# Kernel tuning notes

Hardware: AMD Instinct MI355X
Metric: run time of the kernel (lower is better)

## Reference

```python
import math
import jax
import jax.numpy as jnp
from jax import lax

D_MODEL = 1024
BATCH = 16
SEQ = 2048
DEPTH = 4
DEC_BATCH = 128
DEC_SEQ = 8
PAST_LEN = 8192
PAGE_SIZE = 128

N_MIXERS = 3
N_RWKV = (DEPTH + 2) // 3
N_MLA = (DEPTH + 1) // 3
N_MAMBA = DEPTH // 3

RW_HEAD = 64
RW_HEADS = D_MODEL // RW_HEAD
RW_DECAY_LORA = 64
RW_AAA_LORA = 64
RW_MV_LORA = 32
RW_GATE_LORA = 160
RW_LNX_EPS = 64e-5

MLA_HEADS = 16
MLA_Q_LORA = 512
MLA_KV_LORA = 256
MLA_NOPE = 64
MLA_ROPE = 32
MLA_V = 64
MLA_SCALE = 1.0 / math.sqrt(MLA_NOPE + MLA_ROPE)
ROPE_THETA = 10000.0
Q_BLOCK = 128

MB_INNER = 2 * D_MODEL
MB_HEAD = 64
MB_HEADS = MB_INNER // MB_HEAD
MB_GROUPS = 4
MB_STATE = 128
MB_CONV = 4
MB_CONV_DIM = MB_INNER + 2 * MB_GROUPS * MB_STATE
MB_IN_DIM = MB_INNER + MB_CONV_DIM + MB_HEADS
MB_CHUNK = 128

FFN_HIDDEN = 4 * D_MODEL
NORM_EPS = 1e-6
F32 = jnp.float32


def rmsnorm(x, g):
    xf = x.astype(F32)
    y = xf * lax.rsqrt(jnp.mean(xf * xf, axis=-1, keepdims=True) + NORM_EPS)
    return (y * g.astype(F32)).astype(x.dtype)


def rope(x, pos):
    half = MLA_ROPE // 2
    inv = ROPE_THETA ** (-jnp.arange(half, dtype=F32) / half)
    ang = pos.astype(F32)[:, None] * inv[None, :]
    shape = (pos.shape[0],) + (1,) * (x.ndim - 3) + (half,)
    cos = jnp.cos(ang).reshape(shape).astype(x.dtype)
    sin = jnp.sin(ang).reshape(shape).astype(x.dtype)
    x1, x2 = x[..., :half], x[..., half:]
    return jnp.concatenate([x1 * cos - x2 * sin, x2 * cos + x1 * sin], axis=-1)


def sqrelu_ffn(x, w1, w2):
    return jnp.square(jax.nn.relu(x @ w1)) @ w2


def _wkv_step(S, inp):
    r_t, w_t, k_t, v_t, a_t, b_t = inp
    sa = jnp.einsum('bhij,bhj->bhi', S, a_t)
    S = S * w_t[:, :, None, :] + sa[..., None] * b_t[:, :, None, :] + v_t[..., None] * k_t[:, :, None, :]
    return S, jnp.einsum('bhij,bhj->bhi', S, r_t)


def rwkv_mix(x, shift, wkv, v_first, vres, mu, w_rkv, w0, w1, w2, a0, a1, a2,
             g1, g2, k_k, k_a, r_k, lnx_w, lnx_b, w_o):
    b, t, c = x.shape
    hd = (b, t, RW_HEADS, RW_HEAD)
    x_prev = jnp.concatenate([shift[:, None].astype(x.dtype), x[:, :-1]], axis=1)
    xm = x[None] + (x_prev - x)[None] * mu[:, None, None, :]
    rkv = jnp.einsum('pbtc,pcd->pbtd', xm[:3], w_rkv)
    r, k, v = rkv[0], rkv[1], rkv[2]
    w_log = -jax.nn.softplus(-(w0 + jnp.tanh(xm[3] @ w1) @ w2)) - 0.5
    decay = jnp.exp(-jnp.exp(w_log.astype(F32)))
    if vres is None:
        v_first = v
    else:
        v0, v1, v2 = vres
        v = v + (v_first - v) * jax.nn.sigmoid(v0 + (xm[2] @ v1) @ v2)
    a = jax.nn.sigmoid(a0 + (xm[4] @ a1) @ a2)
    g = jax.nn.sigmoid(xm[5] @ g1) @ g2
    kk = (k * k_k).reshape(hd).astype(F32)
    kk = kk / jnp.maximum(jnp.linalg.norm(kk, axis=-1, keepdims=True), 1e-12)
    k = k * (1.0 + (a - 1.0) * k_a)
    rh, kh, vh, ah = [z.reshape(hd).astype(F32) for z in (r, k, v, a)]
    seq = tuple(jnp.moveaxis(z, 1, 0) for z in (rh, decay.reshape(hd), kh, vh, -kk, kk * ah))
    S, y = lax.scan(_wkv_step, wkv.astype(F32), seq)
    y = jnp.moveaxis(y, 0, 1)
    mean = jnp.mean(y, axis=-1, keepdims=True)
    var = jnp.mean(jnp.square(y - mean), axis=-1, keepdims=True)
    y = (y - mean) * lax.rsqrt(var + RW_LNX_EPS) * lnx_w.reshape(RW_HEADS, RW_HEAD) \
        + lnx_b.reshape(RW_HEADS, RW_HEAD)
    y = y + jnp.sum(rh * kh * r_k, axis=-1, keepdims=True) * vh
    out = (y.reshape(b, t, c).astype(x.dtype) * g) @ w_o
    return out, S, x[:, -1], v_first


def mla_project(x, pos, w_in, q_norm, kv_norm, w_uq, qn_norm, qr_norm, kr_norm):
    h = x @ w_in
    q_a = h[..., :MLA_Q_LORA]
    c_raw = h[..., MLA_Q_LORA:MLA_Q_LORA + MLA_KV_LORA]
    kp_raw = h[..., MLA_Q_LORA + MLA_KV_LORA:]
    q = jnp.einsum('btl,lhd->bthd', rmsnorm(q_a, q_norm), w_uq)
    q_nope = rmsnorm(q[..., :MLA_NOPE], qn_norm)
    q_pe = rope(rmsnorm(q[..., MLA_NOPE:], qr_norm), pos)
    c = rmsnorm(c_raw, kv_norm)
    k_pe = rope(rmsnorm(kp_raw, kr_norm), pos)
    return q_nope, q_pe, c, k_pe


def mla_keys(c, w_uk, kn_norm):
    return rmsnorm(jnp.einsum('...r,rhd->...hd', c, w_uk), kn_norm)


def mla_attend(q_nope, q_pe, k_nope, k_pe, c, mask, w_uv):
    s = jnp.einsum('bqhd,bkhd->bhqk', q_nope, k_nope) + jnp.einsum('bqhd,bkd->bhqk', q_pe, k_pe)
    s = jnp.where(mask, s.astype(F32) * MLA_SCALE, -jnp.inf)
    p = jax.nn.softmax(s, axis=-1).astype(c.dtype)
    o_lat = jnp.einsum('bhqk,bkr->bqhr', p, c)
    return jnp.einsum('bqhr,rhd->bqhd', o_lat, w_uv)


def mla_prompt(x, w_in, q_norm, kv_norm, w_uq, w_uk, w_uv, qn_norm, qr_norm, kn_norm, kr_norm, w_o):
    b, t, _ = x.shape
    pos = jnp.arange(t)
    qn, qp, c, kp = mla_project(x, pos, w_in, q_norm, kv_norm, w_uq, qn_norm, qr_norm, kr_norm)
    kn = mla_keys(c, w_uk, kn_norm)
    nb = t // Q_BLOCK
    qn_b = jnp.swapaxes(qn.reshape(b, nb, Q_BLOCK, MLA_HEADS, MLA_NOPE), 0, 1)
    qp_b = jnp.swapaxes(qp.reshape(b, nb, Q_BLOCK, MLA_HEADS, MLA_ROPE), 0, 1)
    kpos = jnp.arange(t)

    def block(args):
        qn_i, qp_i, i = args
        qpos = i * Q_BLOCK + jnp.arange(Q_BLOCK)
        return mla_attend(qn_i, qp_i, kn, kp, c, kpos[None, :] <= qpos[:, None], w_uv)

    o = lax.map(block, (qn_b, qp_b, jnp.arange(nb)))
    o = jnp.swapaxes(o, 0, 1).reshape(b, t, MLA_HEADS * MLA_V)
    return o @ w_o, c, kp


def mla_sample(x, pool_c, pool_kp, page_table, w_in, q_norm, kv_norm, w_uq, w_uk, w_uv,
               qn_norm, qr_norm, kn_norm, kr_norm, w_o):
    b, t, _ = x.shape
    pos = PAST_LEN + jnp.arange(t)
    qn, qp, c, kp = mla_project(x, pos, w_in, q_norm, kv_norm, w_uq, qn_norm, qr_norm, kr_norm)
    n_past = page_table.shape[1] * PAGE_SIZE
    mask = jnp.concatenate([jnp.ones((t, n_past), bool), jnp.tril(jnp.ones((t, t), bool))], axis=1)

    def one_seq(args):
        pt, qn_s, qp_s, c_s, kp_s = args
        c_all = jnp.concatenate([pool_c[pt].reshape(n_past, MLA_KV_LORA), c_s.astype(pool_c.dtype)], axis=0)
        kp_all = jnp.concatenate([pool_kp[pt].reshape(n_past, MLA_ROPE), kp_s.astype(pool_kp.dtype)], axis=0)
        kn_all = mla_keys(c_all, w_uk, kn_norm)
        return mla_attend(qn_s[None], qp_s[None], kn_all[None], kp_all[None], c_all[None], mask, w_uv)[0]

    o = lax.map(one_seq, (page_table, qn, qp, c, kp))
    return o.reshape(b, t, MLA_HEADS * MLA_V) @ w_o, c, kp


def ssd_scan(xh, dt, A, Bm, Cm, h0, chunk):
    b, t = xh.shape[0], xh.shape[1]
    nc = t // chunk
    r = MB_HEADS // MB_GROUPS

    def to_chunks(z):
        return jnp.moveaxis(z.reshape((b, nc, chunk) + z.shape[2:]), 1, 0)

    xc = to_chunks(xh.astype(F32).reshape(b, t, MB_GROUPS, r, MB_HEAD))
    dtc = to_chunks(dt.astype(F32).reshape(b, t, MB_GROUPS, r))
    Bc = to_chunks(Bm.astype(F32))
    Cc = to_chunks(Cm.astype(F32))
    a_gr = A.reshape(MB_GROUPS, r)
    causal = jnp.tril(jnp.ones((chunk, chunk), bool))[None, :, :, None, None]

    def step(h, inp):
        x_q, dt_q, b_q, c_q = inp
        acum = jnp.cumsum(dt_q * a_gr, axis=1)
        seg = acum[:, :, None] - acum[:, None, :]
        lmat = jnp.exp(jnp.where(causal, seg, -jnp.inf))
        xdt = x_q * dt_q[..., None]
        cb = jnp.einsum('bign,bjgn->bijg', c_q, b_q)
        y = jnp.einsum('bijgr,bjgrp->bigrp', cb[..., None] * lmat, xdt)
        y = y + jnp.einsum('bign,bgrpn->bigrp', c_q, h) * jnp.exp(acum)[..., None]
        to_end = jnp.exp(acum[:, -1:] - acum)
        h = h * jnp.exp(acum[:, -1])[..., None, None] \
            + jnp.einsum('bjgn,bjgrp->bgrpn', b_q, xdt * to_end[..., None])
        return h, y

    h, ys = lax.scan(step, h0.astype(F32).reshape(b, MB_GROUPS, r, MB_HEAD, MB_STATE), (xc, dtc, Bc, Cc))
    y = jnp.moveaxis(ys, 0, 1).reshape(b, t, MB_HEADS, MB_HEAD)
    return y, h.reshape(b, MB_HEADS, MB_HEAD, MB_STATE)


def mamba_mix(x, conv_state, ssm_state, w_in, conv_w, conv_b, dt_bias, a_log, d_skip, norm_w, w_o):
    b, t, _ = x.shape
    zxbcdt = x @ w_in
    z = zxbcdt[..., :MB_INNER]
    xbc = zxbcdt[..., MB_INNER:MB_INNER + MB_CONV_DIM]
    dt_raw = zxbcdt[..., MB_INNER + MB_CONV_DIM:]
    xpad = jnp.concatenate([conv_state.astype(xbc.dtype), xbc], axis=1)
    conv = conv_b + sum(xpad[:, j:j + t] * conv_w[j] for j in range(MB_CONV))
    xbc = jax.nn.silu(conv)
    new_conv = xpad[:, t:]
    gn = MB_GROUPS * MB_STATE
    xs = xbc[..., :MB_INNER].reshape(b, t, MB_HEADS, MB_HEAD)
    Bm = xbc[..., MB_INNER:MB_INNER + gn].reshape(b, t, MB_GROUPS, MB_STATE)
    Cm = xbc[..., MB_INNER + gn:].reshape(b, t, MB_GROUPS, MB_STATE)
# ... rest of the reference not shown
```

## Files before the change

### kernel.hip

```cpp
#include <hip/hip_runtime.h>
#include <cstdio>
#include <math.h>
#include <stdint.h>
#include <stddef.h>
#ifdef CPU_EMU
#define DEV inline
#else
#define DEV __device__ __forceinline__
#endif

namespace cfg {
#ifdef CFG_SMALL
constexpr int D = 128, BATCH = 2, SEQ = 32, DEPTH = 4, DB = 3, DS = 8, PAST = 64, PAGE = 16;
constexpr int RW_DL = 16, RW_AL = 16, RW_VL = 8, RW_GL = 24;
constexpr int MH = 2, QL = 64, KVL = 32;
constexpr int MB_GROUPS = 2;
#else
constexpr int D = 1024, BATCH = 16, SEQ = 2048, DEPTH = 4, DB = 128, DS = 8, PAST = 8192, PAGE = 128;
constexpr int RW_DL = 64, RW_AL = 64, RW_VL = 32, RW_GL = 160;
constexpr int MH = 16, QL = 512, KVL = 256;
constexpr int MB_GROUPS = 4;
#endif
constexpr int N_RWKV = (DEPTH + 2) / 3, N_MLA = (DEPTH + 1) / 3, N_MAMBA = DEPTH / 3;
constexpr int RH = 64, RHEADS = D / RH;
// ... 731 lines not shown
    const int c = lane & 7;
#pragma unroll
    for (int j = 0; j < 4; ++j) { const int n = (lane >> 3) + 8 * j; const LDSP float* s = scr + (8 * c) * 33 + n;
        pg8::u32x4 o; o.x = pk2bf(s[0 * 33], s[1 * 33]); o.y = pk2bf(s[2 * 33], s[3 * 33]); o.z = pk2bf(s[4 * 33], s[5 * 33]); o.w = pk2bf(s[6 * 33], s[7 * 33]);
        *(pg8::u32x4*)(t.wt + (size_t)(t.n0 + n) * t.K + t.k0 + 8 * c) = o; }
    asm volatile("s_waitcnt lgkmcnt(0)" ::: "memory");
}
__device__ __forceinline__ void trj_run(LDSP const int* tab, int njobs, int total, LDSP float* scr, int gw, int ngw, int lane) {
    int j = 0; pg8::f32x4 va[8], vb[8]; TrCur ta, tb;
    int idx = gw;
    bool have = idx < total && trj_issue(tab, njobs, idx, j, va, ta, lane);
    while (have) {
        idx += ngw; const bool hb = idx < total && trj_issue(tab, njobs, idx, j, vb, tb, lane);
        trj_finish(va, ta, scr, lane);
        if (!hb) break;
        idx += ngw; have = idx < total && trj_issue(tab, njobs, idx, j, va, ta, lane);
        trj_finish(vb, tb, scr, lane);
    }
}
__device__ __forceinline__ pg8::f32x4 slab_sum(const float* __restrict__ slab, int ksplit, int m, int q, int lane) {
    using namespace cfg; const int rs = m - MP, pms = rs >> 8, row = rs & 255;
    const float* p = slab + ((size_t)((q * (MS / 256) + pms) * ksplit) * 256 + row) * 256 + 4 * lane;
    pg8::f32x4 s = {0.f, 0.f, 0.f, 0.f};
    for (int k = 0; k < ksplit; ++k) s = s + *(const pg8::f32x4*)(p + (size_t)k * 65536);
    return s;
}
__device__ __forceinline__ void norm_rows_bf16(float* __restrict__ x, const float* __restrict__ gain, bf16_t* xn, const float* __restrict__ slab, int ksplit, int gw, int ngw, int lane) {
    using namespace cfg;
    pg8::f32x4 gv[4];
#pragma unroll
    for (int j = 0; j < 4; ++j) gv[j] = *(const pg8::f32x4*)(gain + 4 * lane + 256 * j);
    for (int m = gw; m < MTOT; m += ngw) {
        float* xr = x + (size_t)m * D; pg8::f32x4 v[4]; float s = 0.f;
#pragma unroll
        for (int j = 0; j < 4; ++j) { v[j] = *(const pg8::f32x4*)(xr + 4 * lane + 256 * j);
            if (ksplit > 1 && m >= MP) { v[j] = v[j] + slab_sum(slab, ksplit, m, j, lane); *(pg8::f32x4*)(xr + 4 * lane + 256 * j) = v[j]; }
            s += (v[j][0] * v[j][0] + v[j][1] * v[j][1]) + (v[j][2] * v[j][2] + v[j][3] * v[j][3]); }
        const float rs = 1.0f / sqrtf(wave_sum64(s) * (1.0f / D) + NORM_EPS);
#pragma unroll
        for (int j = 0; j < 4; ++j) { pg8::u32x2 o; o.x = pk2bf(v[j][0] * rs * gv[j][0], v[j][1] * rs * gv[j][1]); o.y = pk2bf(v[j][2] * rs * gv[j][2], v[j][3] * rs * gv[j][3]);
            *(pg8::u32x2*)(xn + (size_t)m * D + 4 * lane + 256 * j) = o; }
    }
}

__device__ __forceinline__ void fold_sample_rows(float* __restrict__ x, const float* __restrict__ slab, int ksplit, int gw, int ngw, int lane) {
    using namespace cfg;
    for (int m = MP + gw; m < MTOT; m += ngw) {
#pragma unroll
        for (int j = 0; j < 4; ++j) { float* p = x + (size_t)m * D + 4 * lane + 256 * j; *(pg8::f32x4*)p = *(const pg8::f32x4*)p + slab_sum(slab, ksplit, m, j, lane); }
    }
}
struct FastMla {
    float* mh;
    bf16_t *qan, *cb, *kpb;
    bf16_t *qraw, *kvraw;
    bf16_t *qf, *knb, *aob, *vT, *qs;
    float *opart, *lpart;
    bf16_t *wint, *wuqt, *wukvt, *wot;
};
__device__ __forceinline__ void rope_cs(int pos, int i, float& cs, float& sn) {
    const float inv = exp2f(-(float)i * (13.287712379549449f / 16.0f));
    const float ang = (float)pos * inv, kq = rintf(ang * 0.15915494309189535f);
    float rr = fmaf(-kq, 6.28125f, ang); rr = fmaf(-kq, 1.9353071795864769e-3f, rr);
    cs = __cosf(rr); sn = __sinf(rr);
}
__device__ __forceinline__ float bf2f(unsigned short b) { return __uint_as_float(((unsigned)b) << 16); }
__device__ __forceinline__ void mla_norm1_fast(const Ctx& c, const FastMla& fm, int j, int gw, int ngw, int lane) {
    using namespace cfg;
    for (int m = gw; m < MTOT; m += ngw) {
        const float* h = fm.mh + (size_t)m * 1024;
        pg8::f32x4 qv[2]; float s = 0.f;
#pragma unroll
        for (int t = 0; t < 2; ++t) { qv[t] = *(const pg8::f32x4*)(h + 4 * lane + 256 * t); s += (qv[t][0] * qv[t][0] + qv[t][1] * qv[t][1]) + (qv[t][2] * qv[t][2] + qv[t][3] * qv[t][3]); }
        const float rq = 1.0f / sqrtf(wave_sum64(s) * (1.0f / QL) + NORM_EPS);
#pragma unroll
        for (int t = 0; t < 2; ++t) { const pg8::f32x4 g = *(const pg8::f32x4*)(c.in[I_QNORM] + j * QL + 4 * lane + 256 * t);
            pg8::u32x2 o; o.x = pk2bf(qv[t][0] * rq * g[0], qv[t][1] * rq * g[1]); o.y = pk2bf(qv[t][2] * rq * g[2], qv[t][3] * rq * g[3]);
            *(pg8::u32x2*)(fm.qan + (size_t)m * QL + 4 * lane + 256 * t) = o; }
        const pg8::f32x4 cv = *(const pg8::f32x4*)(h + QL + 4 * lane);
        const float rc = 1.0f / sqrtf(wave_sum64((cv[0] * cv[0] + cv[1] * cv[1]) + (cv[2] * cv[2] + cv[3] * cv[3])) * (1.0f / KVL) + NORM_EPS);
        const pg8::f32x4 gc = *(const pg8::f32x4*)(c.in[I_KVNORM] + j * KVL + 4 * lane);
        const pg8::f32x4 cn = {cv[0] * rc * gc[0], cv[1] * rc * gc[1], cv[2] * rc * gc[2], cv[3] * rc * gc[3]};
        float* co = m < MP ? c.out + O_CKVP + ((size_t)j * MP + m) * KVL : c.out + O_CKVS + ((size_t)j * MS + (m - MP)) * KVL;
        *(pg8::f32x4*)(co + 4 * lane) = cn; *(pg8::f32x4*)(c.c + (size_t)m * KVL + 4 * lane) = cn;
        { pg8::u32x2 o; o.x = pk2bf(cn[0], cn[1]); o.y = pk2bf(cn[2], cn[3]); *(pg8::u32x2*)(fm.cb + (size_t)m * KVL + 4 * lane) = o; }
        const float kv = lane < ROPE ? h[QL + KVL + lane] : 0.f;
        const float rk = 1.0f / sqrtf(wave_sum64(kv * kv) * (1.0f / ROPE) + NORM_EPS);
        const float kn = kv * rk * (lane < ROPE ? c.in[I_KRN][j * ROPE + lane] : 0.f);
        const float other = __shfl_xor(kn, 16);
        float cs, sn; rope_cs(row_pos(m), lane & 15, cs, sn);
        const float ro = lane < 16 ? kn * cs - other * sn : kn * cs + other * sn;
        if (lane < ROPE) {
            float* ko = m < MP ? c.out + O_KPEP + ((size_t)j * MP + m) * ROPE : c.out + O_KPES + ((size_t)j * MS + (m - MP)) * ROPE;
            ko[lane] = ro; c.kp[(size_t)m * ROPE + lane] = ro;
            fm.kpb[(size_t)m * ROPE + lane] = (bf16_t)(pk2bf(ro, 0.f) & 0xffffu);
        }
    }
}
__device__ __forceinline__ void mla_norm2_fast(const Ctx& c, const FastMla& fm, int j, int gw, int ngw, int lane) {
    using namespace cfg;
    const int hd = lane >> 2, qt = lane & 3;
    const float QSC = 0.10206207261596575f * 1.4426950408889634f;
    for (int m = gw; m < MTOT; m += ngw) {
        const bf16_t* qr = fm.qraw + (size_t)m * (MH * QD) + hd * QD;
        float v[16]; float s = 0.f;
        { const pg8::u32x4 a = *(const pg8::u32x4*)(qr + 16 * qt), b = *(const pg8::u32x4*)(qr + 16 * qt + 8); const unsigned w[8] = {a.x, a.y, a.z, a.w, b.x, b.y, b.z, b.w};
#pragma unroll
          for (int i = 0; i < 8; ++i) { v[2 * i] = __uint_as_float(w[i] << 16); v[2 * i + 1] = __uint_as_float(w[i] & 0xffff0000u); } }
#pragma unroll
        for (int i = 0; i < 16; ++i) s += v[i] * v[i];
        s += __shfl_xor(s, 1); s += __shfl_xor(s, 2);
        float rs = 1.0f / sqrtf(s * (1.0f / NOPE) + NORM_EPS);
        bf16_t* qo = fm.qf + (size_t)m * (MH * QD) + hd * QD; float* qo32 = c.q + (size_t)m * (MH * QD) + hd * QD;
        { unsigned w[8], w2[8];
#pragma unroll
          for (int i = 0; i < 8; ++i) { const float a = v[2 * i] * rs * c.in[I_QNN][j * NOPE + 16 * qt + 2 * i], b = v[2 * i + 1] * rs * c.in[I_QNN][j * NOPE + 16 * qt + 2 * i + 1];
              w[i] = pk2bf(a * QSC, b * QSC); qo32[16 * qt + 2 * i] = a; qo32[16 * qt + 2 * i + 1] = b;
              w2[i] = pk2bf(a * QSC * c.in[I_KNN][j * NOPE + 16 * qt + 2 * i], b * QSC * c.in[I_KNN][j * NOPE + 16 * qt + 2 * i + 1]); }
          *(pg8::u32x4*)(qo + 16 * qt) = (pg8::u32x4){w[0], w[1], w[2], w[3]}; *(pg8::u32x4*)(qo + 16 * qt + 8) = (pg8::u32x4){w[4], w[5], w[6], w[7]};
          if (m >= MP) { bf16_t* q2 = fm.qs + ((size_t)(((m - MP) >> 3) * MH + hd) * 6 + qt) * 128 + ((m - MP) & 7) * 8;
              *(pg8::u32x4*)(q2) = (pg8::u32x4){w2[0], w2[1], w2[4], w2[5]}; *(pg8::u32x4*)(q2 + 64) = (pg8::u32x4){w2[2], w2[3], w2[6], w2[7]}; } }
        float r8[8]; s = 0.f;
        { const pg8::u32x4 a = *(const pg8::u32x4*)(qr + NOPE + 8 * qt); const unsigned w[4] = {a.x, a.y, a.z, a.w};
#pragma unroll
          for (int i = 0; i < 4; ++i) { r8[2 * i] = __uint_as_float(w[i] << 16); r8[2 * i + 1] = __uint_as_float(w[i] & 0xffff0000u); } }
#pragma unroll
        for (int i = 0; i < 8; ++i) s += r8[i] * r8[i];
        s += __shfl_xor(s, 1); s += __shfl_xor(s, 2);
        rs = 1.0f / sqrtf(s * (1.0f / ROPE) + NORM_EPS);
        { unsigned w[4]; float o8[8];
#pragma unroll
          for (int i = 0; i < 8; ++i) { const float mine = r8[i] * rs * c.in[I_QRN][j * ROPE + 8 * qt + i]; const float oth = __shfl_xor(mine, 2);
              float cs, sn; rope_cs(row_pos(m), (8 * qt + i) & 15, cs, sn);
              o8[i] = qt < 2 ? mine * cs - oth * sn : mine * cs + oth * sn; qo32[NOPE + 8 * qt + i] = o8[i]; }
#pragma unroll
          for (int i = 0; i < 4; ++i) w[i] = pk2bf(o8[2 * i] * QSC, o8[2 * i + 1] * QSC);
          *(pg8::u32x4*)(qo + NOPE + 8 * qt) = (pg8::u32x4){w[0], w[1], w[2], w[3]};
          if (m >= MP) *(pg8::u32x4*)(fm.qs + ((size_t)(((m - MP) >> 3) * MH + hd) * 6 + 4 + (qt >> 1)) * 128 + (qt & 1) * 64 + ((m - MP) & 7) * 8) = (pg8::u32x4){w[0], w[1], w[2], w[3]}; }
        const bf16_t* kr = fm.kvraw + (size_t)m * 2048 + hd * NOPE; s = 0.f;
        { const pg8::u32x4 a = *(const pg8::u32x4*)(kr + 16 * qt), b = *(const pg8::u32x4*)(kr + 16 * qt + 8); const unsigned w[8] = {a.x, a.y, a.z, a.w, b.x, b.y, b.z, b.w};
#pragma unroll
          for (int i = 0; i < 8; ++i) { v[2 * i] = __uint_as_float(w[i] << 16); v[2 * i + 1] = __uint_as_float(w[i] & 0xffff0000u); } }
#pragma unroll
        for (int i = 0; i < 16; ++i) s += v[i] * v[i];
        s += __shfl_xor(s, 1); s += __shfl_xor(s, 2);
        rs = 1.0f / sqrtf(s * (1.0f / NOPE) + NORM_EPS);
        bf16_t* ko = fm.knb + (size_t)m * (MH * NOPE) + hd * NOPE;
        { unsigned w[8];
#pragma unroll
          for (int i = 0; i < 8; ++i) { const float a = v[2 * i] * rs * c.in[I_KNN][j * NOPE + 16 * qt + 2 * i], b = v[2 * i + 1] * rs * c.in[I_KNN][j * NOPE + 16 * qt + 2 * i + 1];
              w[i] = pk2bf(a, b); }
          *(pg8::u32x4*)(ko + 16 * qt) = (pg8::u32x4){w[0], w[1], w[2], w[3]}; *(pg8::u32x4*)(ko + 16 * qt + 8) = (pg8::u32x4){w[4], w[5], w[6], w[7]}; }
    }
}
__device__ __forceinline__ void cvt_f32_bf16(const float* __restrict__ s, bf16_t* d, size_t n, size_t gtid, size_t gsz) {
    for (size_t i = gtid * 4; i < n; i += gsz * 4) { const pg8::f32x4 v = *(const pg8::f32x4*)(s + i); pg8::u32x2 o; o.x = pk2bf(v[0], v[1]); o.y = pk2bf(v[2], v[3]); *(pg8::u32x2*)(d + i) = o; }
}
typedef float f32x16_t __attribute__((ext_vector_type(16)));
typedef pg8::bf16x8 bf16x8v;
constexpr int AT_KROW = 208, AT_VROW = 136, AT_KBUF = 64 * AT_KROW, AT_VBUF = 64 * AT_VROW, AT_LDS = 2 * AT_KBUF + 2 * AT_VBUF;
__device__ __forceinline__ void attn_prompt_fast(const bf16_t* __restrict__ qf, const bf16_t* __restrict__ knb, const bf16_t* __restrict__ kpb, const bf16_t* __restrict__ vT, bf16_t* aob, LDSP unsigned char* lds) {
    using namespace cfg;
    const int tid = (int)tid_now(), w = __builtin_amdgcn_readfirstlane(tid >> 6), lane = tid & 63, l31 = lane & 31, h5 = lane >> 5;
    for (int it = blockIdx.x; it < BATCH * MH * 4; it += gridDim.x) {
        const int bh = it >> 2, pr = it & 3, b = bh / MH, h = bh % MH;
        for (int half = 0; half < 2; ++half) {
            const int qb = half ? 7 - pr : pr, q0 = 256 * qb, nt = 4 * qb + 4;
            const int qg = q0 + 32 * w + l31;
            const size_t mrow = (size_t)b * SEQ + qg;
            bf16x8v qfr[6];
#pragma unroll
            for (int s = 0; s < 6; ++s) qfr[s] = *(const bf16x8v*)(qf + mrow * (MH * QD) + h * QD + 16 * s + 8 * h5);
            f32x16_t O[2];
#pragma unroll
            for (int db = 0; db < 2; ++db)
#pragma unroll
                for (int r = 0; r < 16; ++r) O[db][r] = 0.f;
            float mrun = -1e30f, lrun = 0.f;
            pg8::u32x4 rk, rp, rv;
            const int kkey = tid >> 3, kc8 = tid & 7, pkey = tid >> 2, pc4 = tid & 3;
#define AT_LOAD(t) do { const size_t mk = (size_t)b * SEQ + 64 * (t); \
                rk = *(const pg8::u32x4*)(knb + (mk + kkey) * (MH * NOPE) + h * NOPE + kc8 * 8); \
                if (tid < 256) rp = *(const pg8::u32x4*)(kpb + (mk + pkey) * ROPE + pc4 * 8); \
                rv = *(const pg8::u32x4*)(vT + (size_t)(h * VD + kkey) * MTOT + mk + kc8 * 8); } while (0)
#define AT_STORE(buf) do { LDSP unsigned char* kb_ = lds + (buf) * AT_KBUF; LDSP unsigned char* vb_ = lds + 2 * AT_KBUF + (buf) * AT_VBUF; \
                *(LDSP pg8::u32x4*)(kb_ + kkey * AT_KROW + kc8 * 16) = rk; \
                if (tid < 256) *(LDSP pg8::u32x4*)(kb_ + pkey * AT_KROW + 128 + pc4 * 16) = rp; \
                *(LDSP pg8::u32x2*)(vb_ + kkey * AT_VROW + kc8 * 16) = (pg8::u32x2){rv.x, rv.y}; *(LDSP pg8::u32x2*)(vb_ + kkey * AT_VROW + kc8 * 16 + 8) = (pg8::u32x2){rv.z, rv.w}; } while (0)
            AT_LOAD(0); AT_STORE(0);
            __syncthreads();
            for (int t = 0; t < nt; ++t) {
                if (t + 1 < nt) AT_LOAD(t + 1);
                if (64 * t <= q0 + 32 * w + 31) {
                    const LDSP unsigned char* kb_ = lds + (t & 1) * AT_KBUF; const LDSP unsigned char* vb_ = lds + 2 * AT_KBUF + (t & 1) * AT_VBUF;
                    f32x16_t S[2];
#pragma unroll
                    for (int kb = 0; kb < 2; ++kb)
#pragma unroll
                        for (int r = 0; r < 16; ++r) S[kb][r] = 0.f;
#pragma unroll
                    for (int s = 0; s < 6; ++s)
#pragma unroll
                        for (int kb = 0; kb < 2; ++kb) {
                            const bf16x8v a = *(const LDSP bf16x8v*)(kb_ + (32 * kb + l31) * AT_KROW + (16 * s + 8 * h5) * 2);
                            S[kb] = __builtin_amdgcn_mfma_f32_32x32x16_bf16(a, qfr[s], S[kb], 0, 0, 0);
                        }
                    if (64 * t + 63 > q0 + 32 * w) {
#pragma unroll
                        for (int kb = 0; kb < 2; ++kb)
#pragma unroll
                            for (int r = 0; r < 16; ++r) { const int key = 64 * t + 32 * kb + (r & 3) + 8 * (r >> 2) + 4 * h5; if (key > qg) S[kb][r] = -1e30f; }
                    }
                    float mt = -1e30f;
#pragma unroll
                    for (int kb = 0; kb < 2; ++kb)
#pragma unroll
                        for (int r = 0; r < 16; ++r) mt = fmaxf(mt, S[kb][r]);
// ... 175 lines not shown
        {
            int t_ = tid_; asm volatile("" : "+v"(t_));
            const char* wsrc = (const char*)(fm.wukvt + (size_t)rot * NOPE * KVL); const unsigned vo = (unsigned)t_ * 16u; LDSP unsigned char* wdst = lds + SD_WBUF + (t_ >> 5) * 1040 + (t_ & 31) * 16;
            pg8::u32x4 t0 = *(const pg8::u32x4*)(wsrc + vo), t1 = *(const pg8::u32x4*)(wsrc + 8192 + vo), t2 = *(const pg8::u32x4*)(wsrc + 16384 + vo), t3 = *(const pg8::u32x4*)(wsrc + 24576 + vo);
            *(LDSP pg8::u32x4*)(wdst) = t0; *(LDSP pg8::u32x4*)(wdst + 16640) = t1; *(LDSP pg8::u32x4*)(wdst + 512) = t2; *(LDSP pg8::u32x4*)(wdst + 17152) = t3;
#pragma unroll
            for (int k = 0; k < 4; ++k) wr[k] = *(const pg8::u32x4*)(wsrc + NOPE * KVL * 2 + k * 8192 + vo);
        }
        for (int pi = 0; pi < NPAGES / 2; ++pi) {
            const int pg = __builtin_amdgcn_readfirstlane(c.page_table[s * NPAGES + hf * (NPAGES / 2) + pi]);
            __syncthreads();
            { const char* src = (const char*)(ckv + (size_t)pg * PAGE * KVL); int tid = tid_; asm volatile("" : "+v"(tid));
              pg8::f32x4 v[16];
#pragma unroll
              for (int k = 0; k < 16; ++k) v[k] = __builtin_nontemporal_load((const pg8::f32x4*)(src + (size_t)k * 8192 + (unsigned)tid * 16u));
#pragma unroll
              for (int k = 0; k < 16; ++k) { pg8::u32x2 o; o.x = pk2bf(v[k][0], v[k][1]); o.y = pk2bf(v[k][2], v[k][3]);
                  *(LDSP pg8::u32x2*)(lds + SD_CIMG + ((tid >> 6) + 8 * k) * SD_CROW + (tid & 63) * 8) = o; } }
#if defined(PROBE_DUP) && (PROBE_DUP & (1 << 20))
            { const char* src = (const char*)(ckv + (size_t)pg * PAGE * KVL); int tid = tid_; asm volatile("" : "+v"(tid));
              pg8::f32x4 v[16];
#pragma unroll
              for (int k = 0; k < 16; ++k) v[k] = *(const pg8::f32x4*)(src + (size_t)k * 8192 + (unsigned)tid * 16u);
#pragma unroll
              for (int k = 0; k < 16; ++k) { pg8::u32x2 o; o.x = pk2bf(v[k][0], v[k][1]); o.y = pk2bf(v[k][2], v[k][3]);
                  *(LDSP pg8::u32x2*)(lds + SD_CIMG + ((tid >> 6) + 8 * k) * SD_CROW + (tid & 63) * 8) = o; } }
#endif
            bf16x8v kpfr[2];
            if (dh == 0) {
#pragma unroll
                for (int s_ = 0; s_ < 2; ++s_) { const float* kp = kpe + ((size_t)pg * PAGE + 32 * kb + l31) * ROPE + 16 * s_ + 8 * h5; const pg8::f32x4 a = *(const pg8::f32x4*)kp, b = *(const pg8::f32x4*)(kp + 4);
                    kpfr[s_] = __builtin_bit_cast(bf16x8v, (pg8::u32x4){pk2bf(a[0], a[1]), pk2bf(a[2], a[3]), pk2bf(b[0], b[1]), pk2bf(b[2], b[3])}); }
            }
            asm volatile("s_waitcnt vmcnt(0)" ::: "memory");
            __syncthreads();
            bf16x8v cfr[16];
#pragma unroll
            for (int s_ = 0; s_ < 16; ++s_) cfr[s_] = *(const LDSP bf16x8v*)(lds + SD_CIMG + (32 * kb + l31) * SD_CROW + (16 * s_ + 8 * h5) * 2);
            sd_group<0>(fm, qs, s, lds, w, lane, l31, h5, kb, dh, rot, cfr, kpfr, wr, O, Lacc, B2);
            sd_group<1>(fm, qs, s, lds, w, lane, l31, h5, kb, dh, rot, cfr, kpfr, wr, O, Lacc, B2);
            sd_group<2>(fm, qs, s, lds, w, lane, l31, h5, kb, dh, rot, cfr, kpfr, wr, O, Lacc, B2);
            sd_group<3>(fm, qs, s, lds, w, lane, l31, h5, kb, dh, rot, cfr, kpfr, wr, O, Lacc, B2);
#if defined(PROBE_DUP) && (PROBE_DUP & (1 << 29))
            __syncthreads();
            sd_group<0, false>(fm, qs, s, lds, w, lane, l31, h5, kb, dh, rot, cfr, kpfr, wr, O, Lacc, B2);
            sd_group<1, false>(fm, qs, s, lds, w, lane, l31, h5, kb, dh, rot, cfr, kpfr, wr, O, Lacc, B2);
            sd_group<2, false>(fm, qs, s, lds, w, lane, l31, h5, kb, dh, rot, cfr, kpfr, wr, O, Lacc, B2);
            sd_group<3, false>(fm, qs, s, lds, w, lane, l31, h5, kb, dh, rot, cfr, kpfr, wr, O, Lacc, B2);
#endif
            __syncthreads();
            sd_pv(3, O[3], Lacc, lds, w, lane, l31, h5);
        }
        {float* op = opart + (size_t)it * (MH * DS) * KVL; int lo_ = lane; asm volatile("" : "+v"(lo_)); const int l31 = lo_ & 31, h5 = lo_ >> 5;
#pragma unroll
        for (int g = 0; g < 4; ++g)
#pragma unroll
            for (int r = 0; r < 16; ++r) op[(size_t)((((4 * g + (r >> 2) + rot) & (MH - 1)) << 3) + (r & 3) + 4 * h5) * KVL + 32 * w + l31] = O[g][r];
        __syncthreads();
        LDSP float* ltab = (LDSP float*)(lds + SD_XCH);
        if (l31 < 4) {
#pragma unroll
            for (int r = 0; r < 16; ++r) ltab[w * 128 + l31 * 32 + (r & 3) + 8 * (r >> 2) + 4 * h5] = Lacc[r];
        }
        __syncthreads();
        { const int t2 = (int)tid_now();
        if (t2 < 128) { float a = 0.f;
#pragma unroll
            for (int ww = 0; ww < 8; ++ww) a += ltab[ww * 128 + t2];
            lpart[(size_t)it * 128 + ((((t2 >> 3) + rot) & (MH - 1)) << 3) + (t2 & 7)] = a; } }
        }
    }
}

__device__ __forceinline__ void mla_sample_combine(const Ctx& c, const FastMla& fm, const float* __restrict__ opart, const float* __restrict__ lpart, int j, LDSP unsigned char* lds) {
    using namespace cfg;
    const int tid = (int)tid_now(), w = tid >> 6, lane = tid & 63, gw = blockIdx.x * 8 + w, ngw = gridDim.x * 8;
    const float B2 = mla_b2_bound(c, j, lane);
    LDSP float* ol = (LDSP float*)(lds + w * 8704); LDSP float* ptab = ol + 8 * KVL; LDSP float* lt = ptab + 64;
    const float* wuv = c.in[I_WUV] + (size_t)j * KVL * MH * VD;
    for (int item = gw; item < DB * MH; item += ngw) {
        const int s = item / MH, h = item % MH, q = lane >> 3, jn = lane & 7;
        const size_t rq = (size_t)MP + s * DS + q, rk = (size_t)MP + s * DS + jn;
        const bf16_t* qv = fm.qf + rq * (MH * QD) + h * QD; const bf16_t* kn = fm.knb + rk * (MH * NOPE) + h * NOPE; const bf16_t* kp = fm.kpb + rk * ROPE;
        float sc = 0.f;
#pragma unroll
        for (int d8 = 0; d8 < QD / 8; ++d8) { const pg8::u32x4 a = *(const pg8::u32x4*)(qv + 8 * d8), b = d8 < NOPE / 8 ? *(const pg8::u32x4*)(kn + 8 * d8) : *(const pg8::u32x4*)(kp + 8 * (d8 - NOPE / 8));
            const unsigned aw[4] = {a.x, a.y, a.z, a.w}, bw[4] = {b.x, b.y, b.z, b.w};
#pragma unroll
            for (int e = 0; e < 4; ++e) sc += __uint_as_float(aw[e] << 16) * __uint_as_float(bw[e] << 16) + __uint_as_float(aw[e] & 0xffff0000u) * __uint_as_float(bw[e] & 0xffff0000u); }
        const float p = jn <= q ? exp2f(sc - B2) : 0.f;
        float ls = p; ls += __shfl_xor(ls, 1); ls += __shfl_xor(ls, 2); ls += __shfl_xor(ls, 4);
        ptab[lane] = p;
        if (jn == 0) lt[q] = ls + lpart[(size_t)(2 * s) * 128 + h * DS + q] + lpart[(size_t)(2 * s + 1) * 128 + h * DS + q];
        asm volatile("s_waitcnt lgkmcnt(0)" ::: "memory");
        float cn[DS][4];
#pragma unroll
        for (int jj = 0; jj < DS; ++jj)
#pragma unroll
            for (int k = 0; k < 4; ++k) cn[jj][k] = bf2f(fm.cb[((size_t)MP + s * DS + jj) * KVL + lane + 64 * k]);
#pragma unroll
        for (int qq = 0; qq < DS; ++qq)
#pragma unroll
            for (int k = 0; k < 4; ++k) { const int r = lane + 64 * k;
                float a = opart[((size_t)(2 * s) * 128 + h * DS + qq) * KVL + r] + opart[((size_t)(2 * s + 1) * 128 + h * DS + qq) * KVL + r];
#pragma unroll
                for (int jj = 0; jj < DS; ++jj) a += ptab[qq * 8 + jj] * cn[jj][k];
                ol[qq * KVL + r] = a; }
        asm volatile("s_waitcnt lgkmcnt(0)" ::: "memory");
        float acc[DS];
#pragma unroll
        for (int qq = 0; qq < DS; ++qq) acc[qq] = 0.f;
        for (int r = 0; r < KVL; ++r) { const float wv = wuv[((size_t)r * MH + h) * VD + lane];
#pragma unroll
            for (int qq = 0; qq < DS; ++qq) acc[qq] += ol[qq * KVL + r] * wv; }
#pragma unroll
        for (int qq = 0; qq < DS; ++qq) fm.aob[((size_t)MP + s * DS + qq) * (MH * VD) + h * VD + lane] = (bf16_t)(pk2bf(acc[qq] / lt[qq], 0.f) & 0xffffu);
        asm volatile("s_waitcnt lgkmcnt(0)" ::: "memory");
    }
}

struct FastRw {
    bf16_t* xm;
    bf16_t* rkv;
    bf16_t* hb;
    bf16_t* lu;
    float* vf;
    float* ops;
    bf16_t* yo;
    bf16_t *wrkvt, *lorat, *wot;
};
constexpr int RW_REC = 464;
constexpr int RW_CH = 32;
constexpr int RW_BUF = RW_CH * RW_REC * 4;
struct RwSel { __device__ static __forceinline__ int sel(int pn) { return pn < 12 ? (pn >> 2) : (pn == 15 ? 2 : pn - 9); } };

__device__ __forceinline__ void rw_mix_fast(const Ctx& c, const FastRw& fr, int l, int gw, int ngw, int lane) {
    using namespace cfg; const int j = l / 3;
    const float* gain = c.in[I_NMIX] + l * D;
    for (int m = gw; m < MTOT; m += ngw) {
        const int t = row_t(m), sq = row_seq(m);
        pg8::f32x4 xc[4], xp[4], gv[4]; float s = 0.f, sp = 0.f;
#pragma unroll
        for (int q = 0; q < 4; ++q) { gv[q] = *(const pg8::f32x4*)(gain + 4 * lane + 256 * q); xc[q] = *(const pg8::f32x4*)(c.x + (size_t)m * D + 4 * lane + 256 * q);
            s += (xc[q][0] * xc[q][0] + xc[q][1] * xc[q][1]) + (xc[q][2] * xc[q][2] + xc[q][3] * xc[q][3]); }
        if (t > 0) {
#pragma unroll
            for (int q = 0; q < 4; ++q) { xp[q] = *(const pg8::f32x4*)(c.x + (size_t)(m - 1) * D + 4 * lane + 256 * q); sp += (xp[q][0] * xp[q][0] + xp[q][1] * xp[q][1]) + (xp[q][2] * xp[q][2] + xp[q][3] * xp[q][3]); }
        }
        const float rs = 1.0f / sqrtf(wave_sum64(s) * (1.0f / D) + NORM_EPS), rsp = 1.0f / sqrtf(wave_sum64(sp) * (1.0f / D) + NORM_EPS);
#pragma unroll
        for (int q = 0; q < 4; ++q) {
#pragma unroll
            for (int e = 0; e < 4; ++e) xc[q][e] = xc[q][e] * rs * gv[q][e];
            if (t > 0) {
#pragma unroll
                for (int e = 0; e < 4; ++e) xp[q][e] = xp[q][e] * rsp * gv[q][e];
            } else if (sq < BATCH) xp[q] = (pg8::f32x4){0.f, 0.f, 0.f, 0.f};
            else xp[q] = *(const pg8::f32x4*)(c.in[I_SHIFT] + ((size_t)j * DB + (sq - BATCH)) * D + 4 * lane + 256 * q);
        }
        if (t == seq_len(sq) - 1) {
            float* so = sq < BATCH ? c.out + O_SHP + ((size_t)j * BATCH + sq) * D : c.out + O_SHS + ((size_t)j * DB + (sq - BATCH)) * D;
#pragma unroll
            for (int q = 0; q < 4; ++q) *(pg8::f32x4*)(so + 4 * lane + 256 * q) = xc[q];
        }
#pragma unroll
        for (int p = 0; p < 6; ++p)
#pragma unroll
            for (int q = 0; q < 4; ++q) { const pg8::f32x4 mu = *(const pg8::f32x4*)(c.in[I_MU] + ((size_t)j * 6 + p) * D + 4 * lane + 256 * q);
                pg8::u32x2 o; o.x = pk2bf(xc[q][0] + (xp[q][0] - xc[q][0]) * mu[0], xc[q][1] + (xp[q][1] - xc[q][1]) * mu[1]); o.y = pk2bf(xc[q][2] + (xp[q][2] - xc[q][2]) * mu[2], xc[q][3] + (xp[q][3] - xc[q][3]) * mu[3]);
                *(pg8::u32x2*)(fr.xm + ((size_t)p * MTOT + m) * D + 4 * lane + 256 * q) = o; }
        if (lane < 32) *(unsigned*)(fr.hb + (size_t)m * 384 + 320 + 2 * lane) = 0u;
    }
}
struct EpiRwkv {
    static constexpr bool PERM = true;
    bf16_t* rkv; bf16_t* hb;
    __device__ __forceinline__ void operator()(const pg8::f32x4 (&acc)[2][2][4][2], const pg8::Unit& u, int wr, int wc, int fr, int fq) const {
        using namespace pg8;
        const int row0 = u.pm * BM + wr * 64 + fr, cl0 = wc * 32 + 8 * fq;
        const int pn = u.pn;
        bf16_t* base; int ldc, coff, nvalid, act = 0;
        if (pn < 12) { base = rkv; ldc = 3072; coff = pn * 256; nvalid = 256; }
        else { base = hb; ldc = 384; if (pn == 12) { coff = 0; nvalid = 64; act = 1; } else if (pn == 13) { coff = 64; nvalid = 64; } else if (pn == 14) { coff = 128; nvalid = 160; act = 2; } else { coff = 288; nvalid = 32; } }
#pragma unroll
        for (int ai = 0; ai < 2; ++ai)
#pragma unroll
            for (int m = 0; m < 4; ++m) { bf16_t* rowp = base + (size_t)(row0 + ai * HALF + m * 16) * ldc + coff;
#pragma unroll
                for (int bj = 0; bj < 2; ++bj) { const int cl = cl0 + bj * HALF; if (cl >= nvalid) continue;
                    f32x4 v0 = acc[ai][bj][m][0], v1 = acc[ai][bj][m][1];
                    if (act == 1) {
#pragma unroll
                        for (int e = 0; e < 4; ++e) { v0[e] = tanhf(v0[e]); v1[e] = tanhf(v1[e]); } }
                    else if (act == 2) {
#pragma unroll
                        for (int e = 0; e < 4; ++e) { v0[e] = 1.0f / (1.0f + __expf(-v0[e])); v1[e] = 1.0f / (1.0f + __expf(-v1[e])); } }
                    u32x4 w; w.x = cvt_pk_bf16(v0[0], v0[1]); w.y = cvt_pk_bf16(v0[2], v0[3]); w.z = cvt_pk_bf16(v1[0], v1[1]); w.w = cvt_pk_bf16(v1[2], v1[3]);
// ... 916 lines not shown
```

Measured before the change: 8.349 ms.

## Drop unused fp32 MLA scratch writes and software-pipeline W_UV loads in sample combine

Removes the fp32 stores of normalized KV latent, rope key and query into scratch buffers (c.c, c.kp, c.q) that the fast path apparently no longer reads. In the sample combine, the latent-row loads are hoisted ahead of the score computation and the W_UV projection loop becomes a double-buffered, register-prefetched loop that reads the LDS accumulator as float4 vectors. The aim is to cut global write traffic and hide W_UV load latency. It raises register pressure, and it depends on no other kernel still reading the dropped scratch buffers.

```diff
diff --git a/kernel.hip b/kernel.hip
--- a/kernel.hip
+++ b/kernel.hip
@@ -837,7 +837,7 @@
         const pg8::f32x4 gc = *(const pg8::f32x4*)(c.in[I_KVNORM] + j * KVL + 4 * lane);
         const pg8::f32x4 cn = {cv[0] * rc * gc[0], cv[1] * rc * gc[1], cv[2] * rc * gc[2], cv[3] * rc * gc[3]};
         float* co = m < MP ? c.out + O_CKVP + ((size_t)j * MP + m) * KVL : c.out + O_CKVS + ((size_t)j * MS + (m - MP)) * KVL;
-        *(pg8::f32x4*)(co + 4 * lane) = cn; *(pg8::f32x4*)(c.c + (size_t)m * KVL + 4 * lane) = cn;
+        *(pg8::f32x4*)(co + 4 * lane) = cn;
         { pg8::u32x2 o; o.x = pk2bf(cn[0], cn[1]); o.y = pk2bf(cn[2], cn[3]); *(pg8::u32x2*)(fm.cb + (size_t)m * KVL + 4 * lane) = o; }
         const float kv = lane < ROPE ? h[QL + KVL + lane] : 0.f;
         const float rk = 1.0f / sqrtf(wave_sum64(kv * kv) * (1.0f / ROPE) + NORM_EPS);
@@ -847,7 +847,7 @@
         const float ro = lane < 16 ? kn * cs - other * sn : kn * cs + other * sn;
         if (lane < ROPE) {
             float* ko = m < MP ? c.out + O_KPEP + ((size_t)j * MP + m) * ROPE : c.out + O_KPES + ((size_t)j * MS + (m - MP)) * ROPE;
-            ko[lane] = ro; c.kp[(size_t)m * ROPE + lane] = ro;
+            ko[lane] = ro;
             fm.kpb[(size_t)m * ROPE + lane] = (bf16_t)(pk2bf(ro, 0.f) & 0xffffu);
         }
     }
@@ -866,11 +866,11 @@
         for (int i = 0; i < 16; ++i) s += v[i] * v[i];
         s += __shfl_xor(s, 1); s += __shfl_xor(s, 2);
         float rs = 1.0f / sqrtf(s * (1.0f / NOPE) + NORM_EPS);
-        bf16_t* qo = fm.qf + (size_t)m * (MH * QD) + hd * QD; float* qo32 = c.q + (size_t)m * (MH * QD) + hd * QD;
+        bf16_t* qo = fm.qf + (size_t)m * (MH * QD) + hd * QD;
         { unsigned w[8], w2[8];
 #pragma unroll
           for (int i = 0; i < 8; ++i) { const float a = v[2 * i] * rs * c.in[I_QNN][j * NOPE + 16 * qt + 2 * i], b = v[2 * i + 1] * rs * c.in[I_QNN][j * NOPE + 16 * qt + 2 * i + 1];
-              w[i] = pk2bf(a * QSC, b * QSC); qo32[16 * qt + 2 * i] = a; qo32[16 * qt + 2 * i + 1] = b;
+              w[i] = pk2bf(a * QSC, b * QSC);
               w2[i] = pk2bf(a * QSC * c.in[I_KNN][j * NOPE + 16 * qt + 2 * i], b * QSC * c.in[I_KNN][j * NOPE + 16 * qt + 2 * i + 1]); }
           *(pg8::u32x4*)(qo + 16 * qt) = (pg8::u32x4){w[0], w[1], w[2], w[3]}; *(pg8::u32x4*)(qo + 16 * qt + 8) = (pg8::u32x4){w[4], w[5], w[6], w[7]};
           if (m >= MP) { bf16_t* q2 = fm.qs + ((size_t)(((m - MP) >> 3) * MH + hd) * 6 + qt) * 128 + ((m - MP) & 7) * 8;
@@ -887,7 +887,7 @@
 #pragma unroll
           for (int i = 0; i < 8; ++i) { const float mine = r8[i] * rs * c.in[I_QRN][j * ROPE + 8 * qt + i]; const float oth = __shfl_xor(mine, 2);
               float cs, sn; rope_cs(row_pos(m), (8 * qt + i) & 15, cs, sn);
-              o8[i] = qt < 2 ? mine * cs - oth * sn : mine * cs + oth * sn; qo32[NOPE + 8 * qt + i] = o8[i]; }
+              o8[i] = qt < 2 ? mine * cs - oth * sn : mine * cs + oth * sn; }
 #pragma unroll
           for (int i = 0; i < 4; ++i) w[i] = pk2bf(o8[2 * i] * QSC, o8[2 * i + 1] * QSC);
           *(pg8::u32x4*)(qo + NOPE + 8 * qt) = (pg8::u32x4){w[0], w[1], w[2], w[3]};
@@ -1229,6 +1229,15 @@
         const int s = item / MH, h = item % MH, q = lane >> 3, jn = lane & 7;
         const size_t rq = (size_t)MP + s * DS + q, rk = (size_t)MP + s * DS + jn;
         const bf16_t* qv = fm.qf + rq * (MH * QD) + h * QD; const bf16_t* kn = fm.knb + rk * (MH * NOPE) + h * NOPE; const bf16_t* kp = fm.kpb + rk * ROPE;
+        const float* wp = wuv + (size_t)h * VD + lane;
+        float wa[16];
+#pragma unroll
+        for (int i = 0; i < 16; ++i) wa[i] = wp[(size_t)i * (MH * VD)];
+        float cn[DS][4];
+#pragma unroll
+        for (int jj = 0; jj < DS; ++jj)
+#pragma unroll
+            for (int k = 0; k < 4; ++k) cn[jj][k] = bf2f(fm.cb[((size_t)MP + s * DS + jj) * KVL + lane + 64 * k]);
         float sc = 0.f;
 #pragma unroll
         for (int d8 = 0; d8 < QD / 8; ++d8) { const pg8::u32x4 a = *(const pg8::u32x4*)(qv + 8 * d8), b = d8 < NOPE / 8 ? *(const pg8::u32x4*)(kn + 8 * d8) : *(const pg8::u32x4*)(kp + 8 * (d8 - NOPE / 8));
@@ -1240,11 +1249,6 @@
         ptab[lane] = p;
         if (jn == 0) lt[q] = ls + lpart[(size_t)(2 * s) * 128 + h * DS + q] + lpart[(size_t)(2 * s + 1) * 128 + h * DS + q];
         asm volatile("s_waitcnt lgkmcnt(0)" ::: "memory");
-        float cn[DS][4];
-#pragma unroll
-        for (int jj = 0; jj < DS; ++jj)
-#pragma unroll
-            for (int k = 0; k < 4; ++k) cn[jj][k] = bf2f(fm.cb[((size_t)MP + s * DS + jj) * KVL + lane + 64 * k]);
 #pragma unroll
         for (int qq = 0; qq < DS; ++qq)
 #pragma unroll
@@ -1257,9 +1261,24 @@
         float acc[DS];
 #pragma unroll
         for (int qq = 0; qq < DS; ++qq) acc[qq] = 0.f;
-        for (int r = 0; r < KVL; ++r) { const float wv = wuv[((size_t)r * MH + h) * VD + lane];
-#pragma unroll
-            for (int qq = 0; qq < DS; ++qq) acc[qq] += ol[qq * KVL + r] * wv; }
+        float wb[16];
+        for (int r0 = 0; r0 < KVL; r0 += 32) {
+#pragma unroll
+            for (int i = 0; i < 16; ++i) wb[i] = wp[(size_t)(r0 + 16 + i) * (MH * VD)];
+#pragma unroll
+            for (int i4 = 0; i4 < 4; ++i4)
+#pragma unroll
+                for (int qq = 0; qq < DS; ++qq) { const pg8::f32x4 o4 = *(const LDSP pg8::f32x4*)(ol + qq * KVL + r0 + 4 * i4);
+                    acc[qq] += o4[0] * wa[4 * i4] + o4[1] * wa[4 * i4 + 1] + o4[2] * wa[4 * i4 + 2] + o4[3] * wa[4 * i4 + 3]; }
+            if (r0 + 32 < KVL) {
+#pragma unroll
+                for (int i = 0; i < 16; ++i) wa[i] = wp[(size_t)(r0 + 32 + i) * (MH * VD)]; }
+#pragma unroll
+            for (int i4 = 0; i4 < 4; ++i4)
+#pragma unroll
+                for (int qq = 0; qq < DS; ++qq) { const pg8::f32x4 o4 = *(const LDSP pg8::f32x4*)(ol + qq * KVL + r0 + 16 + 4 * i4);
+                    acc[qq] += o4[0] * wb[4 * i4] + o4[1] * wb[4 * i4 + 1] + o4[2] * wb[4 * i4 + 2] + o4[3] * wb[4 * i4 + 3]; }
+        }
 #pragma unroll
         for (int qq = 0; qq < DS; ++qq) fm.aob[((size_t)MP + s * DS + qq) * (MH * VD) + h * VD + lane] = (bf16_t)(pk2bf(acc[qq] / lt[qq], 0.f) & 0xffffu);
         asm volatile("s_waitcnt lgkmcnt(0)" ::: "memory");
```

Result: no change. 8.190 ms (-1.9%).
